# Performance work log

Hardware: AMD Instinct MI355X
Metric: run time of the kernel (lower is better)

Reference implementation:

```python
import math
import jax
import jax.numpy as jnp
from jax import lax
import numpy as np

D_MODEL = 4096
BATCH = 2
SEQ = 8192
DEPTH = 2

EPS = 1e-6
SSD_W = 2048
SSD_HEAD_DIM = 64
SSD_HEADS = SSD_W // SSD_HEAD_DIM
SSD_GROUPS = 8
SSD_STATE = 128
SSD_CONV = 4
SSD_CHUNK = 128
SSD_CONV_DIM = SSD_W + 2 * SSD_GROUPS * SSD_STATE
SWA_W = 1024
SWA_HEAD_DIM = 64
SWA_HEADS = SWA_W // SWA_HEAD_DIM
SWA_KV_HEADS = 4
WINDOW = 128
REL_BUCKETS = 32
REL_MAX_DIST = 128
GLA_W = 1024
GLA_HEADS = 4
GLA_DV = GLA_W // GLA_HEADS
GLA_DK = GLA_DV // 2
GLA_K_TOT = GLA_HEADS * GLA_DK
GLA_RANK = 16
GLA_TAU = 16.0
GLA_CHUNK = 64
D_MIX = SSD_W + SWA_W + GLA_W
D_FF = 11008
FFN_CONV = 3
SPLIT_SIZES = (SSD_W, SSD_CONV_DIM, SSD_HEADS,
               SWA_W, SWA_KV_HEADS * SWA_HEAD_DIM, SWA_KV_HEADS * SWA_HEAD_DIM,
               GLA_K_TOT, GLA_K_TOT, GLA_W, GLA_W, GLA_RANK)
D_IN = sum(SPLIT_SIZES)


def rmsnorm(x, w):
    xf = x.astype(jnp.float32)
    y = xf * lax.rsqrt(jnp.mean(xf * xf, axis=-1, keepdims=True) + EPS)
    return (y * w.astype(jnp.float32)).astype(x.dtype)


def causal_dwconv(x, w, b):
    K = w.shape[0]
    S = x.shape[1]
    xp = jnp.pad(x, ((0, 0), (K - 1, 0), (0, 0)))
    y = b
    for i in range(K):
        y = y + xp[:, i:i + S] * w[i]
    return y


def t5_bucket(dist):
    max_exact = REL_BUCKETS // 2
    d = jnp.maximum(dist.astype(jnp.float32), 1.0)
    large = max_exact + (jnp.log(d / max_exact) / math.log(REL_MAX_DIST / max_exact)
                         * (REL_BUCKETS - max_exact)).astype(jnp.int32)
    large = jnp.minimum(large, REL_BUCKETS - 1)
    return jnp.where(dist < max_exact, dist, large)


def t5_window_bias(rel_bias):
    qi = jnp.arange(WINDOW)[:, None]
    kj = jnp.arange(2 * WINDOW)[None, :]
    dist = jnp.clip(qi + WINDOW - kj, 0, WINDOW - 1)
    b = rel_bias[t5_bucket(dist)]
    b = jnp.transpose(b, (2, 0, 1))
    return b.reshape(SWA_KV_HEADS, SWA_HEADS // SWA_KV_HEADS, WINDOW, 2 * WINDOW).astype(jnp.float32)


def ssd_chunked(x, dt, A, Bm, Cm):
    b, s, h, p = x.shape
    g, n = Bm.shape[2], Bm.shape[3]
    r = h // g
    L = SSD_CHUNK
    c = s // L
    xd = (x * dt[..., None]).reshape(b, c, L, g, r, p)
    a_cs = jnp.cumsum((dt * A).reshape(b, c, L, g, r), axis=2)
    Bc = Bm.reshape(b, c, L, g, n)
    Cc = Cm.reshape(b, c, L, g, n)
    tril = jnp.tril(jnp.ones((L, L), bool))
    seg = a_cs[:, :, :, None] - a_cs[:, :, None, :]
    decay = jnp.exp(jnp.where(tril[:, :, None, None], seg, -jnp.inf))
    cb = jnp.einsum('bclgn,bcsgn->bclsg', Cc, Bc)
    y_diag = jnp.einsum('bclsgr,bcsgrp->bclgrp', cb[..., None] * decay, xd)
    decay_to_end = jnp.exp(a_cs[:, :, -1:] - a_cs)
    states = jnp.einsum('bcsgn,bcsgrp->bcgrpn', Bc, xd * decay_to_end[..., None])
    chunk_decay = jnp.exp(a_cs[:, :, -1])

    def step(hs, inp):
        st, dec = inp
        return hs * dec[..., None, None] + st, hs

    h0 = jnp.zeros((b, g, r, p, n), jnp.float32)
    _, prev = lax.scan(step, h0, (jnp.moveaxis(states, 1, 0), jnp.moveaxis(chunk_decay, 1, 0)))
    prev = jnp.moveaxis(prev, 0, 1)
    y_off = jnp.einsum('bclgn,bcgrpn->bclgrp', Cc, prev) * jnp.exp(a_cs)[..., None]
    return (y_diag + y_off).reshape(b, s, h, p)


def ssd_mixer(z, xbc, dt_raw, conv_w, conv_b, dt_bias, a_log, d_skip, norm_w):
    Bsz, S, _ = z.shape
    f32 = jnp.float32
    xbc = jax.nn.silu(causal_dwconv(xbc, conv_w, conv_b))
    xs, Bm, Cm = jnp.split(xbc, [SSD_W, SSD_W + SSD_GROUPS * SSD_STATE], axis=-1)
    xs = xs.astype(f32).reshape(Bsz, S, SSD_HEADS, SSD_HEAD_DIM)
    Bm = Bm.astype(f32).reshape(Bsz, S, SSD_GROUPS, SSD_STATE)
    Cm = Cm.astype(f32).reshape(Bsz, S, SSD_GROUPS, SSD_STATE)
    dt = jax.nn.softplus(dt_raw.astype(f32) + dt_bias.astype(f32))
    A = -jnp.exp(a_log.astype(f32))
    y = ssd_chunked(xs, dt, A, Bm, Cm) + xs * d_skip.astype(f32)[:, None]
    y = y.reshape(Bsz, S, SSD_W) * jax.nn.silu(z.astype(f32))
    yg = y.reshape(Bsz, S, SSD_GROUPS, SSD_W // SSD_GROUPS)
    yg = yg * lax.rsqrt(jnp.mean(yg * yg, axis=-1, keepdims=True) + EPS)
    return (yg.reshape(Bsz, S, SSD_W) * norm_w.astype(f32)).astype(z.dtype)


def swa_mixer(q, k, v, sinks, bias, norm_w):
    Bsz, S, _ = q.shape
    W = WINDOW
    nb = S // W
    G = SWA_HEADS // SWA_KV_HEADS
    f32 = jnp.float32
    qb = q.reshape(Bsz, nb, W, SWA_KV_HEADS, G, SWA_HEAD_DIM)
    k = k.reshape(Bsz, S, SWA_KV_HEADS, SWA_HEAD_DIM)
    v = v.reshape(Bsz, S, SWA_KV_HEADS, SWA_HEAD_DIM)

    def band(t):
        prev = jnp.pad(t, ((0, 0), (W, 0), (0, 0), (0, 0)))[:, :S]
        shp = (Bsz, nb, W, SWA_KV_HEADS, SWA_HEAD_DIM)
        return jnp.concatenate([prev.reshape(shp), t.reshape(shp)], axis=2)

    kb, vb = band(k), band(v)
    s = jnp.einsum('bnqhgd,bnkhd->bnhgqk', qb, kb).astype(f32) * (SWA_HEAD_DIM ** -0.5) + bias
    qi = jnp.arange(W)[:, None]
    kj = jnp.arange(2 * W)[None, :]
    dist = qi + W - kj
    valid = (dist >= 0) & (dist < W)
    valid_blk = jnp.where((jnp.arange(nb) == 0)[:, None, None], valid & (kj >= W), valid)
    s = jnp.where(valid_blk[None, :, None, None], s, -jnp.inf)
    sk = sinks.astype(f32).reshape(SWA_KV_HEADS, G)[None, None, :, :, None, None]
    m = jnp.maximum(jnp.max(s, axis=-1, keepdims=True), sk)
    p = jnp.exp(s - m)
    p = p / (jnp.sum(p, axis=-1, keepdims=True) + jnp.exp(sk - m))
    o = jnp.einsum('bnhgqk,bnkhd->bnqhgd', p.astype(v.dtype), vb).reshape(Bsz, S, SWA_W)
    return rmsnorm(o, norm_w)


def gla_mixer(q, k, v, g_out, g_lr, w_gate, b_gate, norm_w):
    Bsz, S, _ = q.shape
    L = GLA_CHUNK
    c = S // L
    f32 = jnp.float32
    log_a = jax.nn.log_sigmoid(g_lr.astype(f32) @ w_gate.astype(f32) + b_gate.astype(f32)) / GLA_TAU
    shp_k = (Bsz, c, L, GLA_HEADS, GLA_DK)
    q = q.astype(f32).reshape(shp_k) * (GLA_DK ** -0.5)
    k = k.astype(f32).reshape(shp_k)
    v = v.astype(f32).reshape(Bsz, c, L, GLA_HEADS, GLA_DV)
    b_cum = jnp.cumsum(log_a.reshape(shp_k), axis=2)
    q_dec = q * jnp.exp(b_cum)
    k_inv = k * jnp.exp(-b_cum)
    causal = jnp.tril(jnp.ones((L, L), bool))
    att = jnp.where(causal, jnp.einsum('bclhk,bcshk->bchls', q_dec, k_inv), 0.0)
    o = jnp.einsum('bchls,bcshv->bclhv', att, v)
    k_end = k * jnp.exp(b_cum[:, :, -1:] - b_cum)
    states = jnp.einsum('bcshk,bcshv->bchkv', k_end, v)
    decay = jnp.exp(b_cum[:, :, -1])

    def step(st_c, inp):
        st, dec = inp
        return st_c * dec[..., None] + st, st_c

    s0 = jnp.zeros((Bsz, GLA_HEADS, GLA_DK, GLA_DV), f32)
    _, prev = lax.scan(step, s0, (jnp.moveaxis(states, 1, 0), jnp.moveaxis(decay, 1, 0)))
    prev = jnp.moveaxis(prev, 0, 1)
    o = o + jnp.einsum('bclhk,bchkv->bclhv', q_dec, prev)
    o = o.reshape(Bsz, S, GLA_HEADS, GLA_DV)
    o = o * lax.rsqrt(jnp.mean(o * o, axis=-1, keepdims=True) + EPS) * norm_w.astype(f32)
    o = o.reshape(Bsz, S, GLA_W) * jax.nn.silu(g_out.astype(f32))
    return o.astype(g_out.dtype)


def setup_inputs(seed: int = 0) -> dict:
    key = jax.random.key(seed)
    ks = jax.random.split(key, 24)
    f32 = jnp.float32
    Ld = DEPTH

    def nrm(k, shape, scale):
        return jax.random.normal(k, shape, f32) * scale

    def gain(k, shape):
        return 1.0 + 0.02 * jax.random.normal(k, shape, f32)

    dt0 = jnp.exp(jax.random.uniform(ks[5], (Ld, SSD_HEADS), f32, math.log(1e-3), math.log(1e-1)))
    dt_bias = dt0 + jnp.log(-jnp.expm1(-dt0))
    a_log = jnp.log(jax.random.uniform(ks[6], (Ld, SSD_HEADS), f32, 1.0, 16.0))
    return {
        "x": nrm(ks[0], (BATCH, SEQ, D_MODEL), 1.0),
        "attn_norm": gain(ks[1], (Ld, D_MODEL)),
        "w_in": nrm(ks[2], (Ld, D_MODEL, D_IN), D_MODEL ** -0.5),
        "ssd_conv_w": nrm(ks[3], (Ld, SSD_CONV, SSD_CONV_DIM), SSD_CONV ** -0.5),
        "ssd_conv_b": nrm(ks[4], (Ld, SSD_CONV_DIM), 0.02),
        "ssd_dt_bias": dt_bias,
        "ssd_a_log": a_log,
        "ssd_d": 1.0 + 0.1 * jax.random.normal(ks[7], (Ld, SSD_HEADS), f32),
        "ssd_norm": gain(ks[8], (Ld, SSD_W)),
        "swa_sinks": nrm(ks[9], (Ld, SWA_HEADS), 1.0),
        "swa_norm": gain(ks[10], (Ld, SWA_W)),
        "gla_w_gate": nrm(ks[11], (Ld, GLA_RANK, GLA_K_TOT), GLA_RANK ** -0.5),
        "gla_b_gate": nrm(ks[12], (Ld, GLA_K_TOT), 0.5),
        "gla_norm": gain(ks[13], (Ld, GLA_DV)),
        "w_out": nrm(ks[14], (Ld, D_MIX, D_MODEL), D_MIX ** -0.5),
        "ffn_norm": gain(ks[15], (Ld, D_MODEL)),
        "w_gate": nrm(ks[16], (Ld, D_MODEL, D_FF), D_MODEL ** -0.5),
        "w_up": nrm(ks[17], (Ld, D_MODEL, D_FF), D_MODEL ** -0.5),
        "ffn_conv_w": nrm(ks[18], (Ld, FFN_CONV, D_FF), FFN_CONV ** -0.5),
        "ffn_conv_b": nrm(ks[19], (Ld, D_FF), 0.02),
        "w_down": nrm(ks[20], (Ld, D_FF, D_MODEL), D_FF ** -0.5),
        "rel_bias": nrm(ks[21], (REL_BUCKETS, SWA_HEADS), 0.5),
        "final_norm": gain(ks[22], (D_MODEL,)),
    }


def reference(x, attn_norm, w_in, ssd_conv_w, ssd_conv_b, ssd_dt_bias, ssd_a_log, ssd_d, ssd_norm,
              swa_sinks, swa_norm, gla_w_gate, gla_b_gate, gla_norm, w_out, ffn_norm, w_gate, w_up,
              ffn_conv_w, ffn_conv_b, w_down, rel_bias, final_norm):
    bias = t5_window_bias(rel_bias)
    split_at = [int(i) for i in np.cumsum(SPLIT_SIZES)[:-1]]
    for l in range(DEPTH):
        h = rmsnorm(x, attn_norm[l])
        proj = h @ w_in[l]
        (z, xbc, dt_raw, sq, sk, sv, gq, gk, gv, gg, glr) = jnp.split(proj, split_at, axis=-1)
        y_a = ssd_mixer(z, xbc, dt_raw, ssd_conv_w[l], ssd_conv_b[l], ssd_dt_bias[l],
                        ssd_a_log[l], ssd_d[l], ssd_norm[l])
        y_b = swa_mixer(sq, sk, sv, swa_sinks[l], bias, swa_norm[l])
        y_c = gla_mixer(gq, gk, gv, gg, glr, gla_w_gate[l], gla_b_gate[l], gla_norm[l])
        x = x + jnp.concatenate([y_a, y_b, y_c], axis=-1) @ w_out[l]
        h = rmsnorm(x, ffn_norm[l])
        gate = causal_dwconv(h @ w_gate[l], ffn_conv_w[l], ffn_conv_b[l])
        x = x + (jax.nn.silu(gate) * (h @ w_up[l])) @ w_down[l]
    return rmsnorm(x, final_norm)
```

## Files before the change

### kernel.hip

```cpp
#include <hip/hip_runtime.h>
#include <cstdio>
#include <cstdint>
namespace pg8 {
#define PG8_LAS __attribute__((address_space(3)))
typedef unsigned short bf16_t;
typedef short bf16x8 __attribute__((ext_vector_type(8)));
typedef float f32x4 __attribute__((ext_vector_type(4)));
typedef unsigned u32x4 __attribute__((ext_vector_type(4)));
constexpr int BM = 256, BK = 64, HALF = 128, HTB = HALF * BK * 2  , STAGE_BYTES = 8 * HTB, NXCD = 8, WGM = 8;

__host__ __device__ __forceinline__ int lds_byte(int r, int c) { const int st = (r >> 4) * 2 + (c >> 5), rr = r & 15, cc = c & 31, ob = rr * 64 + cc * 2; return st * 1024 + (ob ^ (((ob >> 9) & 1) << 5)); }
__host__ __device__ __forceinline__ void stage_rc(int b, int& R, int& C) { const int st = b / 1024, sb = b % 1024, swz = sb ^ (((sb >> 9) & 1) << 5); R = (st >> 1) * 16 + swz / 64; C = (st & 1) * 32 + (swz % 64) / 2; }
__host__ __device__ __forceinline__ int perm32(int rho) { const int n = rho >> 4, i = rho & 15; return 8 * (i >> 2) + 4 * n + (i & 3); }

struct Unit { int pm, pn; };
struct Gemm { const bf16_t* A; const bf16_t* Bt; int M, N, K; };

struct StaticOrder {
    int nM, nN, nwg, G, c;
    __host__ __device__ void init(int M, int N, int G_, int c_) { nM = M / BM; nN = N / BM; nwg = nM * nN; G = G_; c = c_; }
    __host__ __device__ bool next(int i, Unit& u) const {
        const long L = (long)i * G + c; if (L >= nwg) return false;
        int wgid = (int)L; { const int q = nwg / NXCD, r = nwg % NXCD, xcd = wgid % NXCD, off = wgid / NXCD; wgid = (xcd < r ? xcd * (q + 1) : r * (q + 1) + (xcd - r) * q) + off; }
        const int nig = WGM * nN, gid = wgid / nig, fm = gid * WGM, gsz = (nM - fm) < WGM ? (nM - fm) : WGM;
        u.pm = fm + ((wgid % nig) % gsz); u.pn = (wgid % nig) / gsz; return true;
    }
    __device__ __forceinline__ void a_ready(const Unit&) const {}
    __device__ __forceinline__ void done(const Unit&) const {}
};

__device__ __forceinline__ unsigned cvt_pk_bf16(float lo, float hi) { unsigned r; asm volatile("v_cvt_pk_bf16_f32 %0, %1, %2" : "=v"(r) : "v"(lo), "v"(hi)); return r; }

struct EpiBf16 {
    static constexpr bool PERM = true, AFTER_DRAIN = false;
    bf16_t* O; int ldc;
    __device__ __forceinline__ void operator()(const f32x4 (&acc)[2][2][4][2], const Unit& u, int wr, int wc, int fr, int fq) const {
        const int row0 = u.pm * BM + wr * 64 + fr; const int col0 = u.pn * BM + wc * 32 + 8 * fq;
#pragma unroll
        for (int ai = 0; ai < 2; ++ai)
#pragma unroll
            for (int m = 0; m < 4; ++m) { bf16_t* rowp = O + (size_t)(row0 + ai * HALF + m * 16) * ldc + col0;
#pragma unroll
                for (int bj = 0; bj < 2; ++bj) { const f32x4 v0 = acc[ai][bj][m][0], v1 = acc[ai][bj][m][1];
                    u32x4 w; w.x = cvt_pk_bf16(v0[0], v0[1]); w.y = cvt_pk_bf16(v0[2], v0[3]); w.z = cvt_pk_bf16(v1[0], v1[1]); w.w = cvt_pk_bf16(v1[2], v1[3]);
                    *(u32x4*)(rowp + bj * HALF) = w; } }
    }
};
template <int CTRL> __device__ __forceinline__ float dpp_old(float old, float v) { return __int_as_float(__builtin_amdgcn_update_dpp(__float_as_int(old), __float_as_int(v), CTRL, 0xf, 0xf, false)); }
struct EpiGateUp {
    static constexpr bool PERM = true, AFTER_DRAIN = false;
    bf16_t* ACT; const float* cw; const float* cb; float* HTG; float* HTU; float* HBG; int dff;
    __device__ __forceinline__ void operator()(const f32x4 (&acc)[2][2][4][2], const Unit& u, int wr, int wc, int fr, int fq) const {
        const int j0 = u.pn * 128 + wc * 32 + 8 * fq;
        float w0[8], w1[8], w2[8], bb[8];
#pragma unroll
        for (int h = 0; h < 2; ++h) { const f32x4 a = *(const f32x4*)(cw + j0 + 4 * h), b = *(const f32x4*)(cw + dff + j0 + 4 * h), c = *(const f32x4*)(cw + 2 * dff + j0 + 4 * h), d = *(const f32x4*)(cb + j0 + 4 * h);
#pragma unroll
            for (int e = 0; e < 4; ++e) { w0[4 * h + e] = a[e]; w1[4 * h + e] = b[e]; w2[4 * h + e] = c[e]; bb[4 * h + e] = d[e]; } }
#pragma unroll
        for (int ai = 0; ai < 2; ++ai) {
            const int rowb = u.pm * BM + ai * HALF + wr * 64; const size_t blk = (size_t)(rowb >> 6);
#pragma unroll
            for (int m = 0; m < 4; ++m) {
                const int row = rowb + 16 * m + fr; float o[8];
#pragma unroll
                for (int n = 0; n < 2; ++n)
#pragma unroll
                    for (int e = 0; e < 4; ++e) { const int k = 4 * n + e; const float g0 = acc[ai][0][m][n][e], up = acc[ai][1][m][n][e]; const float gp = m > 0 ? acc[ai][0][m > 0 ? m - 1 : 0][n][e] : 0.f;
                        const float g1 = dpp_old<0x111>(dpp_old<0x121>(0.f, gp), g0), g2 = dpp_old<0x112>(dpp_old<0x122>(0.f, gp), g0);
                        const float gc = bb[k] + w0[k] * g2 + w1[k] * g1 + w2[k] * g0; o[k] = gc / (1.f + __expf(-gc)) * up; }
                u32x4 w; w.x = cvt_pk_bf16(o[0], o[1]); w.y = cvt_pk_bf16(o[2], o[3]); w.z = cvt_pk_bf16(o[4], o[5]); w.w = cvt_pk_bf16(o[6], o[7]);
                *(u32x4*)(ACT + (size_t)row * dff + j0) = w;
                if (m == 0 && fr < 2) { float* pg = HTG + (blk * 2 + fr) * dff + j0; float* pu = HTU + (blk * 2 + fr) * dff + j0;
                    *(f32x4*)pg = acc[ai][0][0][0]; *(f32x4*)(pg + 4) = acc[ai][0][0][1]; *(f32x4*)pu = acc[ai][1][0][0]; *(f32x4*)(pu + 4) = acc[ai][1][0][1]; }
                if (m == 3 && fr >= 14) { float* pg = HBG + (blk * 2 + (fr - 14)) * dff + j0; *(f32x4*)pg = acc[ai][0][3][0]; *(f32x4*)(pg + 4) = acc[ai][0][3][1]; }
            }
        }
    }
};
struct EpiRes {
    static constexpr bool PERM = false, AFTER_DRAIN = false;
    const float* base; float* out; int ldc;
    __device__ __forceinline__ void operator()(const f32x4 (&acc)[2][2][4][2], const Unit& u, int wr, int wc, int fr, int fq) const {
        const int row0 = u.pm * BM + wr * 64 + fr, col0 = u.pn * BM + wc * 32 + 4 * fq;
#pragma unroll
        for (int ai = 0; ai < 2; ++ai)
#pragma unroll
            for (int m = 0; m < 4; ++m) { const size_t off = (size_t)(row0 + ai * HALF + m * 16) * ldc + col0;
#pragma unroll
                for (int bj = 0; bj < 2; ++bj)
#pragma unroll
                    for (int n = 0; n < 2; ++n) { const f32x4 bs = *(const f32x4*)(base + off + bj * HALF + n * 16); *(f32x4*)(out + off + bj * HALF + n * 16) = bs + acc[ai][bj][m][n]; } }
    }
};
template <class Epi, class Sched, bool ALIGN_EPI = false, bool SP2 = false>
__device__ __forceinline__ void gemm_phase(PG8_LAS unsigned char* lds, const Gemm g, const Sched& S, const Epi& E) {
    const int tid = threadIdx.x, wid = __builtin_amdgcn_readfirstlane(tid >> 6), lane = tid & 63, wr = wid >> 2, wc = wid & 3, fr = lane & 15, fq = lane >> 4;
    const int K = g.K, nt = K / BK;
    unsigned voffA[2], voffB[2];
#pragma unroll
    for (int i = 0; i < 2; ++i) { int R, C; stage_rc(tid * 16 + i * 8192, R, C); const int Rb = Epi::PERM ? ((R & ~31) + perm32(R & 31)) : R;
        voffA[i] = (unsigned)(R * K + C) * 2u; voffB[i] = (unsigned)(Rb * K + C) * 2u; }
    const size_t kstep = (size_t)(BK * 2);
    const size_t hstep = (size_t)HALF * K * 2;
    const size_t tstep = 2 * hstep;
    const unsigned ldsw = (unsigned)wid * 1024u;
    const int aoff = lds_byte(wr * 64 + fr, fq * 8), boff = lds_byte(wc * 32 + fr, fq * 8);
#define PG8_SA(b, h) (((b) * 2 + (h)) * HTB)
#define PG8_SB(b, h) ((4 + (b) * 2 + (h)) * HTB)
#define PG8_STAGE(bufoff, gbase, voff) do { _Pragma("unroll") for (int _i = 0; _i < 2; ++_i) \
        __builtin_amdgcn_global_load_lds((const unsigned*)((const char*)(gbase) + (voff)[_i]), (PG8_LAS unsigned*)(lds + (bufoff) + ldsw + _i * 8192), 16, 0, 0); } while (0)
#define PG8_LDA(dst, b, h) do { _Pragma("unroll") for (int m = 0; m < 4; ++m) _Pragma("unroll") for (int k = 0; k < 2; ++k) dst[m][k] = *(const PG8_LAS bf16x8*)(lds + PG8_SA(b, h) + aoff + m * 2048 + k * 1024); } while (0)
#define PG8_LDB(dst, b, h) do { _Pragma("unroll") for (int n = 0; n < 2; ++n) _Pragma("unroll") for (int k = 0; k < 2; ++k) dst[n][k] = *(const PG8_LAS bf16x8*)(lds + PG8_SB(b, h) + boff + n * 2048 + k * 1024); } while (0)
#define PG8_MMA(ai, bj, At, Bt) do { __builtin_amdgcn_s_setprio(1); _Pragma("unroll") for (int m = 0; m < 4; ++m) _Pragma("unroll") for (int n = 0; n < 2; ++n) _Pragma("unroll") for (int k = 0; k < 2; ++k) \
        acc[ai][bj][m][n] = __builtin_amdgcn_mfma_f32_16x16x32_bf16(Bt[n][k], At[m][k], acc[ai][bj][m][n], 0, 0, 0); __builtin_amdgcn_s_setprio(0); } while (0)
#define PG8_WAIT_V(n) asm volatile("s_waitcnt vmcnt(" #n ")" ::: "memory")
#define PG8_WAIT_L(n) asm volatile("s_waitcnt lgkmcnt(" #n ")" ::: "memory")
#define PG8_BAR __builtin_amdgcn_s_barrier()
#define PG8_SCHED __builtin_amdgcn_sched_barrier(0)
    Unit cur, nxt; int ui = 0;
    if (!S.next(0, cur)) return;
    f32x4 acc[2][2][4][2];
#pragma unroll
    for (int a = 0; a < 2; ++a)
#pragma unroll
        for (int b = 0; b < 2; ++b)
#pragma unroll
            for (int m = 0; m < 4; ++m)
// ... 68 lines not shown
    }
    PG8_WAIT_V(0);
    if constexpr (!ALIGN_EPI) { if (wr == 0) PG8_BAR; }
    PG8_BAR;
    if constexpr (Epi::AFTER_DRAIN) { E.fused(acc, cur, wr, wc, fr, fq, lds, wid, lane); S.done(cur); }
#undef PG8_SA
#undef PG8_SB
#undef PG8_STAGE
#undef PG8_LDA
#undef PG8_LDB
#undef PG8_MMA
#undef PG8_WAIT_V
#undef PG8_WAIT_L
#undef PG8_BAR
#undef PG8_SCHED
}
}

constexpr int NWAVES = 8, NTHR = NWAVES * 64;
constexpr int BATCH = 2, SEQ = 8192, M = BATCH * SEQ, DM = 4096, DEPTH = 2;
constexpr int SSD_W = 2048, SSD_H = 32, SSD_CD = 4096;
constexpr int SWA_W = 1024, SWA_H = 16;
constexpr int GLA_W = 1024, GLA_KT = 512;
constexpr int DFF = 11008, DIN = 10800, DINP = 11008, DGU = 2 * DFF;
constexpr float EPS = 1e-6f;
constexpr int C_Z = 0, C_XBC = 2048, C_DT = 6144, C_SQ = 6176, C_SK = 7200, C_SV = 7456, C_GQ = 7712, C_GK = 8224, C_GV = 8736, C_GG = 9760, C_GLR = 10784;
enum { I_X = 0, I_ATTN_NORM, I_W_IN, I_SSD_CONV_W, I_SSD_CONV_B, I_SSD_DT_BIAS, I_SSD_A_LOG, I_SSD_D, I_SSD_NORM, I_SWA_SINKS, I_SWA_NORM, I_GLA_W_GATE, I_GLA_B_GATE, I_GLA_NORM,
       I_W_OUT, I_FFN_NORM, I_W_GATE, I_W_UP, I_FFN_CONV_W, I_FFN_CONV_B, I_W_DOWN, I_REL_BIAS, I_FINAL_NORM, N_IN };

constexpr size_t MiB = 1u << 20;
constexpr size_t WS_CTL = 0, CTL_ZERO_BYTES = 1 * MiB;
constexpr size_t WS_WIN = 1 * MiB;
constexpr size_t WS_WOUT = 87 * MiB;
constexpr size_t WS_WGU = 119 * MiB;
constexpr size_t WS_WDN = 291 * MiB;
constexpr size_t WS_H = 377 * MiB;
constexpr size_t WS_R = 505 * MiB;
constexpr size_t WS_PROJ = WS_R;
constexpr size_t WS_XBC = WS_R + 344 * MiB;
constexpr size_t WS_QD = WS_R + 472 * MiB;
constexpr size_t WS_KI = WS_R + 488 * MiB;
constexpr size_t WS_DT = WS_R + 520 * MiB;
constexpr size_t WS_ACS = WS_R + 522 * MiB;
constexpr size_t WS_DEC = WS_R + 524 * MiB;
constexpr size_t WS_GDEC = WS_R + 525 * MiB;
constexpr size_t WS_ST = WS_R + 528 * MiB;
constexpr size_t WS_PV = WS_R + 656 * MiB;
constexpr size_t WS_GST = WS_R + 720 * MiB;
constexpr size_t WS_GPV = WS_R + 848 * MiB;
constexpr size_t WS_OSWA = WS_R + 912 * MiB;
constexpr size_t WS_Y = WS_R + 976 * MiB;
constexpr size_t WS_ACT = WS_R + 688 * MiB;
constexpr size_t WS_HTG = WS_R + 1032 * MiB, WS_HTU = WS_R + 1054 * MiB, WS_HBG = WS_R + 1076 * MiB;
constexpr size_t WS_END = WS_R + 1104 * MiB;
static_assert(DEPTH == 2 && (size_t)DINP * DM * 2 == 86 * MiB && (size_t)DGU * DM * 2 == 172 * MiB && (size_t)M * DINP * 2 == 344 * MiB , "ws map");
constexpr int CW_BAR = 4096;

constexpr int RING_BYTES = 131072;
constexpr int MISC_OFF = 147456 - 256;
constexpr int LDS_BYTES = 147456;

#define GAS __attribute__((address_space(1)))
#define LAS __attribute__((address_space(3)))
typedef unsigned short bf16;
typedef unsigned v4u __attribute__((ext_vector_type(4)));
typedef unsigned v2u __attribute__((ext_vector_type(2)));
typedef float f32x4 __attribute__((ext_vector_type(4)));
typedef GAS unsigned gu32;
#define RLX_AGENT __ATOMIC_RELAXED, __HIP_MEMORY_SCOPE_AGENT
#define LDS_WAIT() asm volatile("s_waitcnt lgkmcnt(0)" ::: "memory")
__device__ __forceinline__ unsigned f2bf(float f) { unsigned u = __builtin_bit_cast(unsigned, f); return (u + 0x7fffu + ((u >> 16) & 1u)) >> 16; }
__device__ __forceinline__ unsigned pk2(float lo, float hi) { return f2bf(lo) | (f2bf(hi) << 16); }
__device__ __forceinline__ float bflo(unsigned w) { return __uint_as_float(w << 16); }
__device__ __forceinline__ float bfhi(unsigned w) { return __uint_as_float(w & 0xffff0000u); }
__device__ __forceinline__ float bf1(bf16 h) { return __uint_as_float((unsigned)h << 16); }
__device__ __forceinline__ float silu_f(float x) { return x / (1.f + __expf(-x)); }
__device__ __forceinline__ float wave_sum(float v) {
#pragma unroll
    for (int o = 1; o < 64; o <<= 1) v += __shfl_xor(v, o);
    return v;
}
template <int CTRL> __device__ __forceinline__ float dpp_f(float v) { return __int_as_float(__builtin_amdgcn_update_dpp(0, __float_as_int(v), CTRL, 0xf, 0xf, false)); }
__device__ __forceinline__ float row16_sum(float v) { v += dpp_f<0xB1>(v); v += dpp_f<0x4E>(v); v += dpp_f<0x124>(v); v += dpp_f<0x128>(v); return v; }
__device__ __forceinline__ float pair_sum(float v) { return v + dpp_f<0xB1>(v); }
#define XB_TMO      128
#define XB_XCNT(j)  (256  + 64 * (j))
#define XB_XSUB(j)  (1280 + 64 * (j))
#define XB_XGEN(j)  (2304 + 64 * (j))
#define XB_TOP      3328
#define XB_TOPGEN   3392
#define XCD_BAR_WORDS 3456
#define XB_SPIN_CAP (1u << 18)

__device__ __forceinline__ unsigned xb_ld(unsigned* p)              { return __hip_atomic_load(p, __ATOMIC_RELAXED, __HIP_MEMORY_SCOPE_AGENT); }
__device__ __forceinline__ unsigned xb_add(unsigned* p, unsigned v) { return __hip_atomic_fetch_add(p, v, __ATOMIC_RELAXED, __HIP_MEMORY_SCOPE_AGENT); }
__device__ __forceinline__ unsigned xb_xcc_id() { return (unsigned)__builtin_amdgcn_s_getreg((3 << 11) | 20) & 0xFu; }
#define XB_SPIN(cond, bar) do { unsigned _sp = 0; while (cond) { __builtin_amdgcn_s_sleep(1); \
    if ((++_sp & 255u) == 0u) { if (xb_ld(&(bar)[XB_TMO])) break; if (_sp > XB_SPIN_CAP) { atomicAdd(&(bar)[XB_TMO], 1u); break; } } } } while (0)

struct XcdBarrier {
    unsigned* bar; unsigned x;
    volatile LAS unsigned* st;
};

__device__ __forceinline__ XcdBarrier xcd_barrier_post(unsigned* bar, volatile LAS unsigned* st) {
    XcdBarrier b; b.bar = bar; b.x = xb_xcc_id(); b.st = st;
    if (threadIdx.x == 0) (void)xb_add(&bar[XB_XCNT(b.x)], 1u);
// ... 180 lines not shown
            float mx = sink;
#pragma unroll
            for (int kt = 0; kt < 10; ++kt)
#pragma unroll
                for (int r = 0; r < 4; ++r) { const int dist = c + 128 - 16 * kt - 4 * hq - r; const int s = q0 - 128 + j0 + 16 * kt + 4 * hq + r;
                    const bool valid = (dist >= 0) && (dist < 128) && (s >= 0);
                    const float sc = valid ? sacc[kt][r] * 0.125f + tb[head * 192 + dist + 32] : -1e30f;
                    sacc[kt][r] = sc; mx = fmaxf(mx, sc); }
            mx = xmax4(mx); float sum = 0.f;
#pragma unroll
            for (int kt = 0; kt < 10; ++kt)
#pragma unroll
                for (int r = 0; r < 4; ++r) { const float p = __expf(sacc[kt][r] - mx); sacc[kt][r] = p; sum += p; }
            sum = xsum4(sum); const float inv = 1.f / (sum + __expf(sink - mx));
            f32x4 oacc[4];
#pragma unroll
            for (int dt = 0; dt < 4; ++dt) oacc[dt] = (f32x4){0.f, 0.f, 0.f, 0.f};
#pragma unroll
            for (int ks = 0; ks < 5; ++ks) { const bf16x8 pf = pack8(sacc[2 * ks], sacc[2 * ks + 1]);
#pragma unroll
                for (int dt = 0; dt < 4; ++dt) oacc[dt] = mfma16(trfrag(Vimg, SWA_VSTRIDE, j0 + 32 * ks + 4 * hq, j0 + 32 * ks + 16 + 4 * hq, 16 * dt, lane), pf, oacc[dt]); }
            float sq = 0.f; float* op = OSWA + (size_t)(b * SEQ + q0 + j0 + c) * SWA_W + head * 64 + 4 * hq;
#pragma unroll
            for (int dt = 0; dt < 4; ++dt) { const f32x4 o = oacc[dt] * inv; sq += (o.x * o.x + o.y * o.y) + (o.z * o.z + o.w * o.w); *(GAS f32x4*)(op + 16 * dt) = o; }
            if (qt == 0) ssq0 += sq; else ssq1 += sq;
        }
    }
    ssq0 = xsum4(ssq0); ssq1 = xsum4(ssq1);
    if (hq == 0) { ssqx[w * 32 + c] = ssq0; ssqx[w * 32 + 16 + c] = ssq1; }
    asm volatile("s_waitcnt vmcnt(0)" ::: "memory");
    __syncthreads();
    const float* swa_norm = C.in[I_SWA_NORM] + (size_t)l * SWA_W;
#pragma nounroll
    for (int qt = 0; qt < 2; ++qt) { const int qi = 16 * qt + c;
        const float tot = ssqx[(qhalf + 0) * 32 + qi] + ssqx[(qhalf + 2) * 32 + qi] + ssqx[(qhalf + 4) * 32 + qi] + ssqx[(qhalf + 6) * 32 + qi];
        const float rstd = 1.f / sqrtf(tot * (1.f / 1024.f) + EPS);
        const size_t row = (size_t)(b * SEQ + q0 + 32 * qhalf + qi);
#pragma unroll
        for (int kvh = 0; kvh < 4; ++kvh)
#pragma unroll
            for (int dt = 0; dt < 4; ++dt) { const int col = (kvh * 4 + g) * 64 + 16 * dt + 4 * hq; const f32x4 o = *(const GAS f32x4*)(OSWA + row * SWA_W + col); const f32x4 gn = *(const GAS f32x4*)(swa_norm + col);
                v2u ow; ow.x = pk2(o.x * rstd * gn.x, o.y * rstd * gn.y); ow.y = pk2(o.z * rstd * gn.z, o.w * rstd * gn.w); *(GAS v2u*)(Y + row * DM + 2048 + col) = ow; } }
}

constexpr int N_SWA_UNITS = BATCH * (SEQ / 64);

constexpr int SSD_L = 128, SSD_NC = SEQ / SSD_L, GLA_L = 64, GLA_NC = SEQ / GLA_L;
constexpr int N_SSD_CU = BATCH * SSD_NC * 8, N_GLA_CU = BATCH * GLA_NC * 4;
constexpr int XI_STRIDE = 528, BI_STRIDE = 272;

__device__ __forceinline__ void prep_phase(Ctx& C, int l) {
    const bf16* PROJ = (const bf16*)(C.ws + WS_PROJ); bf16* XBC = (bf16*)(C.ws + WS_XBC);
    const int tid = C.tid, lane = C.lane;
    { const int gw = C.bid * NWAVES + C.wave;
      if ((gw & 15) == 0 && (gw >> 4) < BATCH * SSD_NC && lane < SSD_H) {
          const int bc = gw >> 4; const size_t row0 = (size_t)bc * SSD_L;
          float* DT = (float*)(C.ws + WS_DT); float* ACS = (float*)(C.ws + WS_ACS); float* DEC = (float*)(C.ws + WS_DEC);
          const float dtb = C.in[I_SSD_DT_BIAS][l * SSD_H + lane], Ah = -expf(C.in[I_SSD_A_LOG][l * SSD_H + lane]);
          float cs = 0.f;
#pragma unroll 8
          for (int s = 0; s < SSD_L; ++s) { const float xr = bf1(PROJ[(row0 + s) * DINP + C_DT + lane]) + dtb; const float dt = xr > 20.f ? xr : log1pf(expf(xr)); cs += dt * Ah;
              DT[(row0 + s) * SSD_H + lane] = dt; ACS[(row0 + s) * SSD_H + lane] = cs; }
          DEC[bc * SSD_H + lane] = expf(cs);
      } }
    { const float* conv_w = C.in[I_SSD_CONV_W] + (size_t)l * 4 * SSD_CD; const float* conv_b = C.in[I_SSD_CONV_B] + (size_t)l * SSD_CD;
      constexpr int NIT = (M / 16) * 512;
      for (int it = C.bid * NTHR + tid; it < NIT; it += C.G * NTHR) {
          const int cg = it & 511, rb = it >> 9, c0 = 8 * cg, t0 = 16 * rb;
          float wv[4][8], bb[8];
#pragma unroll
          for (int i = 0; i < 4; ++i) { const f32x4 a = *(const GAS f32x4*)(conv_w + i * SSD_CD + c0), b2 = *(const GAS f32x4*)(conv_w + i * SSD_CD + c0 + 4);
              wv[i][0] = a.x; wv[i][1] = a.y; wv[i][2] = a.z; wv[i][3] = a.w; wv[i][4] = b2.x; wv[i][5] = b2.y; wv[i][6] = b2.z; wv[i][7] = b2.w; }
          { const f32x4 a = *(const GAS f32x4*)(conv_b + c0), b2 = *(const GAS f32x4*)(conv_b + c0 + 4); bb[0] = a.x; bb[1] = a.y; bb[2] = a.z; bb[3] = a.w; bb[4] = b2.x; bb[5] = b2.y; bb[6] = b2.z; bb[7] = b2.w; }
          float x0[8], x1[8], x2[8];
          const bool first = (t0 % SEQ) == 0;
          { v4u r0 = (v4u){0u, 0u, 0u, 0u}, r1 = r0, r2 = r0;
            if (!first) { r0 = *(const GAS v4u*)(PROJ + (size_t)(t0 - 3) * DINP + C_XBC + c0); r1 = *(const GAS v4u*)(PROJ + (size_t)(t0 - 2) * DINP + C_XBC + c0); r2 = *(const GAS v4u*)(PROJ + (size_t)(t0 - 1) * DINP + C_XBC + c0); }
            x0[0] = bflo(r0.x); x0[1] = bfhi(r0.x); x0[2] = bflo(r0.y); x0[3] = bfhi(r0.y); x0[4] = bflo(r0.z); x0[5] = bfhi(r0.z); x0[6] = bflo(r0.w); x0[7] = bfhi(r0.w);
            x1[0] = bflo(r1.x); x1[1] = bfhi(r1.x); x1[2] = bflo(r1.y); x1[3] = bfhi(r1.y); x1[4] = bflo(r1.z); x1[5] = bfhi(r1.z); x1[6] = bflo(r1.w); x1[7] = bfhi(r1.w);
            x2[0] = bflo(r2.x); x2[1] = bfhi(r2.x); x2[2] = bflo(r2.y); x2[3] = bfhi(r2.y); x2[4] = bflo(r2.z); x2[5] = bfhi(r2.z); x2[6] = bflo(r2.w); x2[7] = bfhi(r2.w); }
#pragma unroll 4
          for (int r = 0; r < 16; ++r) {
              const v4u rw = *(const GAS v4u*)(PROJ + (size_t)(t0 + r) * DINP + C_XBC + c0);
              float x3[8], o[8];
              x3[0] = bflo(rw.x); x3[1] = bfhi(rw.x); x3[2] = bflo(rw.y); x3[3] = bfhi(rw.y); x3[4] = bflo(rw.z); x3[5] = bfhi(rw.z); x3[6] = bflo(rw.w); x3[7] = bfhi(rw.w);
#pragma unroll
              for (int e = 0; e < 8; ++e) { const float a = bb[e] + wv[0][e] * x0[e] + wv[1][e] * x1[e] + wv[2][e] * x2[e] + wv[3][e] * x3[e]; o[e] = silu_f(a); x0[e] = x1[e]; x1[e] = x2[e]; x2[e] = x3[e]; }
              v4u ow; ow.x = pk2(o[0], o[1]); ow.y = pk2(o[2], o[3]); ow.z = pk2(o[4], o[5]); ow.w = pk2(o[6], o[7]);
              *(GAS v4u*)(XBC + (size_t)(t0 + r) * SSD_CD + c0) = ow;
          }
      } }
    { LAS float* glr = (LAS float*)C.lds;
      bf16* QD = (bf16*)(C.ws + WS_QD); bf16* KI = (bf16*)(C.ws + WS_KI); float* GDEC = (float*)(C.ws + WS_GDEC);
      const float* w_gate = C.in[I_GLA_W_GATE] + (size_t)l * 16 * GLA_KT; const float bgv = C.in[I_GLA_B_GATE][l * GLA_KT + tid];
      float wg[16];
#pragma unroll
      for (int r = 0; r < 16; ++r) wg[r] = w_gate[r * GLA_KT + tid];
      for (int ck = C.bid; ck < BATCH * GLA_NC; ck += C.G) {
          const size_t row0 = (size_t)ck * GLA_L;
          __syncthreads();
          if (tid < 128) { const int t = tid >> 1, hf = tid & 1; const v4u r = *(const GAS v4u*)(PROJ + (row0 + t) * DINP + C_GLR + 8 * hf);
              *(LAS f32x4*)(glr + t * 16 + 8 * hf) = (f32x4){bflo(r.x), bfhi(r.x), bflo(r.y), bfhi(r.y)}; *(LAS f32x4*)(glr + t * 16 + 8 * hf + 4) = (f32x4){bflo(r.z), bfhi(r.z), bflo(r.w), bfhi(r.w)}; }
          __syncthreads();
          float cum = 0.f;
#pragma unroll 8
          for (int t = 0; t < GLA_L; ++t) {
              const float qv = bf1(PROJ[(row0 + t) * DINP + C_GQ + tid]), kv = bf1(PROJ[(row0 + t) * DINP + C_GK + tid]);
              float z = bgv;
#pragma unroll
              for (int r4 = 0; r4 < 4; ++r4) { const f32x4 gv = *(const LAS f32x4*)(glr + t * 16 + 4 * r4); z += gv.x * wg[4 * r4] + gv.y * wg[4 * r4 + 1] + gv.z * wg[4 * r4 + 2] + gv.w * wg[4 * r4 + 3]; }
              const float ls = fminf(z, 0.f) - __logf(1.f + __expf(-fabsf(z))); cum += ls * 0.0625f;
              QD[(row0 + t) * GLA_KT + tid] = (bf16)f2bf(qv * 0.08838834764831845f * __expf(cum)); KI[(row0 + t) * GLA_KT + tid] = (bf16)f2bf(kv * __expf(-cum));
          }
          GDEC[(size_t)ck * GLA_KT + tid] = __expf(cum);
      } }
}

__device__ __forceinline__ void gla_c1_unit(Ctx& C, int unit) {
    const int h = unit & 3, ck = unit >> 2; const size_t row0 = (size_t)ck * GLA_L;
    const int tid = C.tid, lane = C.lane, w = C.wave, c = lane & 15, hq = lane >> 4;
    LAS unsigned char* KEimg = C.lds; LAS unsigned char* Vimg = C.lds + 64 * BI_STRIDE;
    const bf16* PROJ = (const bf16*)(C.ws + WS_PROJ); const bf16* KI = (const bf16*)(C.ws + WS_KI); const float* GDEC = (const float*)(C.ws + WS_GDEC); bf16* GST = (bf16*)(C.ws + WS_GST);
    __syncthreads();
    { const int cg = tid & 15; const f32x4 d0 = *(const GAS f32x4*)(GDEC + (size_t)ck * GLA_KT + h * 128 + 8 * cg), d1 = *(const GAS f32x4*)(GDEC + (size_t)ck * GLA_KT + h * 128 + 8 * cg + 4);
#pragma unroll
      for (int it = 0; it < 2; ++it) { const int t = (tid + NTHR * it) >> 4; const v4u r = *(const GAS v4u*)(KI + (row0 + t) * GLA_KT + h * 128 + 8 * cg);
          v4u o; o.x = pk2(bflo(r.x) * d0.x, bfhi(r.x) * d0.y); o.y = pk2(bflo(r.y) * d0.z, bfhi(r.y) * d0.w); o.z = pk2(bflo(r.z) * d1.x, bfhi(r.z) * d1.y); o.w = pk2(bflo(r.w) * d1.z, bfhi(r.w) * d1.w);
          *(LAS v4u*)(KEimg + t * BI_STRIDE + 16 * cg) = o; } }
#pragma unroll
    for (int it = 0; it < 4; ++it) { const int idx = tid + NTHR * it, t = idx >> 5, cg = idx & 31; *(LAS v4u*)(Vimg + t * XI_STRIDE + 16 * cg) = *(const GAS v4u*)(PROJ + (row0 + t) * DINP + C_GV + h * 256 + 8 * cg); }
    __syncthreads();
    f32x4 acc[16];
#pragma unroll
    for (int nt = 0; nt < 16; ++nt) acc[nt] = (f32x4){0.f, 0.f, 0.f, 0.f};
#pragma unroll
    for (int ks = 0; ks < 2; ++ks) { const bf16x8 af = trfrag(KEimg, BI_STRIDE, 32 * ks + 8 * hq, 32 * ks + 8 * hq + 4, 16 * w, lane);
#pragma unroll
        for (int nt = 0; nt < 16; ++nt) acc[nt] = mfma16(af, trfrag(Vimg, XI_STRIDE, 32 * ks + 8 * hq, 32 * ks + 8 * hq + 4, 16 * nt, lane), acc[nt]); }
    bf16* gp = GST + (size_t)unit * 32768 + 16 * w + 4 * hq;
#pragma unroll
    for (int nt = 0; nt < 16; ++nt) { v2u o; o.x = pk2(acc[nt].x, acc[nt].y); o.y = pk2(acc[nt].z, acc[nt].w); *(GAS v2u*)(gp + (size_t)(16 * nt + c) * 128) = o; }
}

// ... 202 lines not shown
    for (int u = C.bid; u < N_SWA_UNITS; u += C.G) swa_unit_mfma(C, l, u);
}
__device__ __forceinline__ void mix_c3_phase(Ctx& C, int l) {
    for (int u = C.bid; u < N_SSD_CU; u += C.G) ssd_c3_unit(C, l, u);
    for (int u = C.bid; u < N_GLA_CU; u += C.G) gla_c3_unit(C, l, u);
}

__device__ __forceinline__ void act_fixup_phase(Ctx& C, int l) {
    bf16* ACT = (bf16*)(C.ws + WS_ACT); const float* HTG = (const float*)(C.ws + WS_HTG); const float* HTU = (const float*)(C.ws + WS_HTU); const float* HBG = (const float*)(C.ws + WS_HBG);
    const float* cw = C.in[I_FFN_CONV_W] + (size_t)l * 3 * DFF; const float* cb = C.in[I_FFN_CONV_B] + (size_t)l * DFF;
    constexpr int NC4 = DFF / 4, NIT = (M / 64) * 2 * NC4;
    for (int it = C.bid * NTHR + C.tid; it < NIT; it += C.G * NTHR) {
        const int c4 = it % NC4, ri = it / NC4, i = ri & 1, blk = ri >> 1, c0 = 4 * c4; const bool first = (blk % (SEQ / 64)) == 0;
        const f32x4 z4 = (f32x4){0.f, 0.f, 0.f, 0.f};
        const f32x4 g0 = *(const GAS f32x4*)(HTG + ((size_t)blk * 2 + i) * DFF + c0), up = *(const GAS f32x4*)(HTU + ((size_t)blk * 2 + i) * DFF + c0);
        const f32x4 pb1 = first ? z4 : *(const GAS f32x4*)(HBG + ((size_t)(blk - 1) * 2 + 1) * DFF + c0), pb0 = first ? z4 : *(const GAS f32x4*)(HBG + ((size_t)(blk - 1) * 2 + 0) * DFF + c0);
        const f32x4 g1 = i ? *(const GAS f32x4*)(HTG + ((size_t)blk * 2 + 0) * DFF + c0) : pb1, g2 = i ? pb1 : pb0;
        const f32x4 w0 = *(const GAS f32x4*)(cw + c0), w1 = *(const GAS f32x4*)(cw + DFF + c0), w2 = *(const GAS f32x4*)(cw + 2 * DFF + c0), bb = *(const GAS f32x4*)(cb + c0);
        f32x4 o;
#pragma unroll
        for (int e = 0; e < 4; ++e) { const float gc = bb[e] + w0[e] * g2[e] + w1[e] * g1[e] + w2[e] * g0[e]; o[e] = silu_f(gc) * up[e]; }
        v2u ow; ow.x = pk2(o.x, o.y); ow.y = pk2(o.z, o.w); *(GAS v2u*)(ACT + (size_t)(64 * blk + i) * DFF + c0) = ow;
    }
}

constexpr int PH_PER_LAYER = 11, PH_FINAL = DEPTH * PH_PER_LAYER, N_PHASES = PH_FINAL + 1;
#ifndef MK_ONE_LAUNCH
#define MK_ONE_LAUNCH 1
#endif
__global__ void __launch_bounds__(NTHR, 2) fwd_kernel(Args args) {
    extern __shared__ __attribute__((aligned(16))) unsigned char lds[];
    Ctx C;
    C.lds = (LAS unsigned char*)lds;
    C.tid = threadIdx.x; C.lane = C.tid & 63; C.wave = __builtin_amdgcn_readfirstlane(C.tid >> 6);
    C.G = gridDim.x; C.bid = blockIdx.x;
    C.in = args.in; C.out = args.out; C.ws = args.ws;
    volatile LAS unsigned* MISC = (volatile LAS unsigned*)(C.lds + MISC_OFF);
    for (int u = C.tid; u < (LDS_BYTES - MISC_OFF) / 4; u += NTHR) ((LAS unsigned*)(C.lds + MISC_OFF))[u] = 0u;
    __syncthreads();
    gu32* ctl = (gu32*)(args.ws + WS_CTL);
    XcdBarrier bar = xcd_barrier_post((unsigned*)(ctl + CW_BAR) + args.li * XCD_BAR_WORDS, MISC + 8);
    const int lo = args.ph_lo, hi = args.ph_hi;
#define IN(k) (lo <= (k) && (k) < hi)
#define SEAM(k) do { if (IN(k) && IN((k) + 1)) xcd_barrier(bar); } while (0)
    float* xres = args.out;
    bf16* H = (bf16*)(args.ws + WS_H);
#define LAYER_BODY(l) do { \
        const int pb = l * PH_PER_LAYER; \
        const float* xin = (l == 0) ? args.in[I_X] : (const float*)xres; \
        if (IN(pb + 0)) { convert_weights(C, l); rmsnorm_phase(C, xin, args.in[I_ATTN_NORM] + (size_t)l * DM, H); } \
        SEAM(pb + 0); \
        if (IN(pb + 1)) { \
            pg8::Gemm g{H, (const bf16*)(args.ws + WS_WIN), M, DINP, DM}; pg8::StaticOrder S; S.init(M, DINP, C.G, C.bid); \
            pg8::EpiBf16 E{(bf16*)(args.ws + WS_PROJ), DINP}; \
            pg8::gemm_phase<pg8::EpiBf16, pg8::StaticOrder, true, true>(C.lds, g, S, E); \
        } \
        SEAM(pb + 1); \
        if (IN(pb + 2)) prep_phase(C, l); \
        SEAM(pb + 2); \
        if (IN(pb + 3)) mix_c1_phase(C, l); \
        SEAM(pb + 3); \
        if (IN(pb + 4)) scan_phase(C); \
        SEAM(pb + 4); \
        if (IN(pb + 5)) mix_c3_phase(C, l); \
        SEAM(pb + 5); \
        if (IN(pb + 6)) { \
            pg8::Gemm g{(const bf16*)(args.ws + WS_Y), (const bf16*)(args.ws + WS_WOUT), M, DM, DM}; pg8::StaticOrder S; S.init(M, DM, C.G, C.bid); \
            pg8::EpiRes E{xin, xres, DM}; \
            pg8::gemm_phase<pg8::EpiRes, pg8::StaticOrder, true, true>(C.lds, g, S, E); \
        } \
        SEAM(pb + 6); \
        if (IN(pb + 7)) rmsnorm_phase(C, xres, args.in[I_FFN_NORM] + (size_t)l * DM, H); \
        SEAM(pb + 7); \
        if (IN(pb + 8)) { \
            pg8::Gemm g{H, (const bf16*)(args.ws + WS_WGU), M, DGU, DM}; pg8::StaticOrder S; S.init(M, DGU, C.G, C.bid); \
            pg8::EpiGateUp E{(bf16*)(args.ws + WS_ACT), args.in[I_FFN_CONV_W] + (size_t)l * 3 * DFF, args.in[I_FFN_CONV_B] + (size_t)l * DFF, (float*)(args.ws + WS_HTG), (float*)(args.ws + WS_HTU), (float*)(args.ws + WS_HBG), DFF}; \
            pg8::gemm_phase<pg8::EpiGateUp, pg8::StaticOrder, true, true>(C.lds, g, S, E); \
        } \
        SEAM(pb + 8); \
        if (IN(pb + 9)) act_fixup_phase(C, l); \
        SEAM(pb + 9); \
        if (IN(pb + 10)) { \
            pg8::Gemm g{(const bf16*)(args.ws + WS_ACT), (const bf16*)(args.ws + WS_WDN), M, DM, DFF}; pg8::StaticOrder S; S.init(M, DM, C.G, C.bid); \
            pg8::EpiRes E{xres, xres, DM}; \
            pg8::gemm_phase<pg8::EpiRes, pg8::StaticOrder, true, true>(C.lds, g, S, E); \
        } \
        SEAM(pb + 10); \
     \
    } while (0)
    LAYER_BODY(0);
    LAYER_BODY(1);
#undef LAYER_BODY
    if (IN(PH_FINAL)) final_norm_phase(C, xres, args.in[I_FINAL_NORM]);
#undef IN
#undef SEAM
}

extern "C" void kernel_launch(void* const* d_in, const int* in_sizes, int n_in, void* d_out, int out_size, void* d_ws, size_t ws_size, hipStream_t stream) {
    static int grid = 0;
    if (grid == 0) {
        if (n_in != N_IN || out_size != M * DM || ws_size < WS_END) { fprintf(stderr, "kernel_launch: unexpected shapes (n_in %d, out %d, ws %zu < %zu)\n", n_in, out_size, ws_size, (size_t)WS_END); grid = -1; return; }
        int dev = 0, cus = 0, per_cu = 0;
        if (hipGetDevice(&dev) != hipSuccess || hipDeviceGetAttribute(&cus, hipDeviceAttributeMultiprocessorCount, dev) != hipSuccess) { grid = -1; return; }
        if (hipFuncSetAttribute((const void*)fwd_kernel, hipFuncAttributeMaxDynamicSharedMemorySize, LDS_BYTES) != hipSuccess) { fprintf(stderr, "kernel_launch: hipFuncSetAttribute failed\n"); grid = -1; return; }
        if (hipOccupancyMaxActiveBlocksPerMultiprocessor(&per_cu, (const void*)fwd_kernel, NTHR, LDS_BYTES) != hipSuccess || per_cu < 1) { fprintf(stderr, "kernel_launch: occupancy query says %d\n", per_cu); (void)hipGetLastError(); grid = -1; return; }
        grid = cus;
    }
    if (grid < 0) return;
// ... 13 lines not shown
```

Measured before the change: 12.28 ms.

## Fuse SSD causal depthwise conv and SiLU into input-projection GEMM epilogue

```diff
diff --git a/kernel.hip b/kernel.hip
--- a/kernel.hip
+++ b/kernel.hip
@@ -74,6 +74,55 @@
                 if (m == 0 && fr < 2) { float* pg = HTG + (blk * 2 + fr) * dff + j0; float* pu = HTU + (blk * 2 + fr) * dff + j0;
                     *(f32x4*)pg = acc[ai][0][0][0]; *(f32x4*)(pg + 4) = acc[ai][0][0][1]; *(f32x4*)pu = acc[ai][1][0][0]; *(f32x4*)(pu + 4) = acc[ai][1][0][1]; }
                 if (m == 3 && fr >= 14) { float* pg = HBG + (blk * 2 + (fr - 14)) * dff + j0; *(f32x4*)pg = acc[ai][0][3][0]; *(f32x4*)(pg + 4) = acc[ai][0][3][1]; }
+            }
+        }
+    }
+};
+struct EpiProjConv {
+    static constexpr bool PERM = true, AFTER_DRAIN = false;
+    bf16_t* O; int ldc; bf16_t* XBC; const float* cw; const float* cb; float* HT; float* HB;
+    __device__ __forceinline__ void operator()(const f32x4 (&acc)[2][2][4][2], const Unit& u, int wr, int wc, int fr, int fq) const {
+        if (u.pn < 8 || u.pn >= 24) {
+            const int row0 = u.pm * BM + wr * 64 + fr; const int col0 = u.pn * BM + wc * 32 + 8 * fq;
+#pragma unroll
+            for (int ai = 0; ai < 2; ++ai)
+#pragma unroll
+                for (int m = 0; m < 4; ++m) { bf16_t* rowp = O + (size_t)(row0 + ai * HALF + m * 16) * ldc + col0;
+#pragma unroll
+                    for (int bj = 0; bj < 2; ++bj) { const f32x4 v0 = acc[ai][bj][m][0], v1 = acc[ai][bj][m][1];
+                        u32x4 w; w.x = cvt_pk_bf16(v0[0], v0[1]); w.y = cvt_pk_bf16(v0[2], v0[3]); w.z = cvt_pk_bf16(v1[0], v1[1]); w.w = cvt_pk_bf16(v1[2], v1[3]);
+                        *(u32x4*)(rowp + bj * HALF) = w; } }
+            return;
+        }
+#pragma unroll
+        for (int bj = 0; bj < 2; ++bj) {
+            const int c0 = (u.pn - 8) * BM + bj * HALF + wc * 32 + 8 * fq;
+            float wv[4][8], bb[8];
+#pragma unroll
+            for (int h = 0; h < 2; ++h) { const f32x4 d = *(const f32x4*)(cb + c0 + 4 * h);
+#pragma unroll
+                for (int e = 0; e < 4; ++e) bb[4 * h + e] = d[e];
+#pragma unroll
+                for (int i = 0; i < 4; ++i) { const f32x4 a = *(const f32x4*)(cw + i * 4096 + c0 + 4 * h);
+#pragma unroll
+                    for (int e = 0; e < 4; ++e) wv[i][4 * h + e] = a[e]; } }
+#pragma unroll
+            for (int ai = 0; ai < 2; ++ai) {
+                const int rowb = u.pm * BM + ai * HALF + wr * 64; const size_t blk = (size_t)(rowb >> 6);
+#pragma unroll
+                for (int m = 0; m < 4; ++m) {
+                    const int row = rowb + 16 * m + fr; float o[8];
+#pragma unroll
+                    for (int n = 0; n < 2; ++n)
+#pragma unroll
+                        for (int e = 0; e < 4; ++e) { const int k = 4 * n + e; const float x0 = acc[ai][bj][m][n][e]; const float xp = m > 0 ? acc[ai][bj][m > 0 ? m - 1 : 0][n][e] : 0.f;
+                            const float x1 = dpp_old<0x111>(dpp_old<0x121>(0.f, xp), x0), x2 = dpp_old<0x112>(dpp_old<0x122>(0.f, xp), x0), x3 = dpp_old<0x113>(dpp_old<0x123>(0.f, xp), x0);
+                            const float a = bb[k] + wv[0][k] * x3 + wv[1][k] * x2 + wv[2][k] * x1 + wv[3][k] * x0; o[k] = a / (1.f + __expf(-a)); }
+                    u32x4 w; w.x = cvt_pk_bf16(o[0], o[1]); w.y = cvt_pk_bf16(o[2], o[3]); w.z = cvt_pk_bf16(o[4], o[5]); w.w = cvt_pk_bf16(o[6], o[7]);
+                    *(u32x4*)(XBC + (size_t)row * 4096 + c0) = w;
+                    if (m == 0 && fr < 3) { float* p = HT + (blk * 3 + fr) * 4096 + c0; *(f32x4*)p = acc[ai][bj][0][0]; *(f32x4*)(p + 4) = acc[ai][bj][0][1]; }
+                    if (m == 3 && fr >= 13) { float* p = HB + (blk * 3 + (fr - 13)) * 4096 + c0; *(f32x4*)p = acc[ai][bj][3][0]; *(f32x4*)(p + 4) = acc[ai][bj][3][1]; }
+                }
             }
         }
     }
@@ -248,7 +297,8 @@
 constexpr size_t WS_Y = WS_R + 976 * MiB;
 constexpr size_t WS_ACT = WS_R + 688 * MiB;
 constexpr size_t WS_HTG = WS_R + 1032 * MiB, WS_HTU = WS_R + 1054 * MiB, WS_HBG = WS_R + 1076 * MiB;
-constexpr size_t WS_END = WS_R + 1104 * MiB;
+constexpr size_t WS_XHT = WS_R + 504 * MiB, WS_XHB = WS_R + 1104 * MiB;
+constexpr size_t WS_END = WS_R + 1120 * MiB;
 static_assert(DEPTH == 2 && (size_t)DINP * DM * 2 == 86 * MiB && (size_t)DGU * DM * 2 == 172 * MiB && (size_t)M * DINP * 2 == 344 * MiB , "ws map");
 constexpr int CW_BAR = 4096;
 
@@ -535,8 +585,8 @@
 __device__ __forceinline__ void prep_phase(Ctx& C, int l) {
     const bf16* PROJ = (const bf16*)(C.ws + WS_PROJ); bf16* XBC = (bf16*)(C.ws + WS_XBC);
     const int tid = C.tid, lane = C.lane;
-    { const int gw = C.bid * NWAVES + C.wave;
-      if ((gw & 15) == 0 && (gw >> 4) < BATCH * SSD_NC && lane < SSD_H) {
+    { const int gw0 = C.bid * NWAVES + C.wave;
+      for (int gw = gw0; gw < BATCH * SSD_NC * 16; gw += C.G * NWAVES) if ((gw & 15) == 0 && lane < SSD_H) {
           const int bc = gw >> 4; const size_t row0 = (size_t)bc * SSD_L;
           float* DT = (float*)(C.ws + WS_DT); float* ACS = (float*)(C.ws + WS_ACS); float* DEC = (float*)(C.ws + WS_DEC);
           const float dtb = C.in[I_SSD_DT_BIAS][l * SSD_H + lane], Ah = -expf(C.in[I_SSD_A_LOG][l * SSD_H + lane]);
@@ -547,31 +597,19 @@
           DEC[bc * SSD_H + lane] = expf(cs);
       } }
     { const float* conv_w = C.in[I_SSD_CONV_W] + (size_t)l * 4 * SSD_CD; const float* conv_b = C.in[I_SSD_CONV_B] + (size_t)l * SSD_CD;
-      constexpr int NIT = (M / 16) * 512;
+      const float* HT = (const float*)(C.ws + WS_XHT); const float* HB = (const float*)(C.ws + WS_XHB);
+      constexpr int NIT = (M / 64) * 3 * 1024;
       for (int it = C.bid * NTHR + tid; it < NIT; it += C.G * NTHR) {
-          const int cg = it & 511, rb = it >> 9, c0 = 8 * cg, t0 = 16 * rb;
-          float wv[4][8], bb[8];
-#pragma unroll
-          for (int i = 0; i < 4; ++i) { const f32x4 a = *(const GAS f32x4*)(conv_w + i * SSD_CD + c0), b2 = *(const GAS f32x4*)(conv_w + i * SSD_CD + c0 + 4);
-              wv[i][0] = a.x; wv[i][1] = a.y; wv[i][2] = a.z; wv[i][3] = a.w; wv[i][4] = b2.x; wv[i][5] = b2.y; wv[i][6] = b2.z; wv[i][7] = b2.w; }
-          { const f32x4 a = *(const GAS f32x4*)(conv_b + c0), b2 = *(const GAS f32x4*)(conv_b + c0 + 4); bb[0] = a.x; bb[1] = a.y; bb[2] = a.z; bb[3] = a.w; bb[4] = b2.x; bb[5] = b2.y; bb[6] = b2.z; bb[7] = b2.w; }
-          float x0[8], x1[8], x2[8];
-          const bool first = (t0 % SEQ) == 0;
-          { v4u r0 = (v4u){0u, 0u, 0u, 0u}, r1 = r0, r2 = r0;
-            if (!first) { r0 = *(const GAS v4u*)(PROJ + (size_t)(t0 - 3) * DINP + C_XBC + c0); r1 = *(const GAS v4u*)(PROJ + (size_t)(t0 - 2) * DINP + C_XBC + c0); r2 = *(const GAS v4u*)(PROJ + (size_t)(t0 - 1) * DINP + C_XBC + c0); }
-            x0[0] = bflo(r0.x); x0[1] = bfhi(r0.x); x0[2] = bflo(r0.y); x0[3] = bfhi(r0.y); x0[4] = bflo(r0.z); x0[5] = bfhi(r0.z); x0[6] = bflo(r0.w); x0[7] = bfhi(r0.w);
-            x1[0] = bflo(r1.x); x1[1] = bfhi(r1.x); x1[2] = bflo(r1.y); x1[3] = bfhi(r1.y); x1[4] = bflo(r1.z); x1[5] = bfhi(r1.z); x1[6] = bflo(r1.w); x1[7] = bfhi(r1.w);
-            x2[0] = bflo(r2.x); x2[1] = bfhi(r2.x); x2[2] = bflo(r2.y); x2[3] = bfhi(r2.y); x2[4] = bflo(r2.z); x2[5] = bfhi(r2.z); x2[6] = bflo(r2.w); x2[7] = bfhi(r2.w); }
-#pragma unroll 4
-          for (int r = 0; r < 16; ++r) {
-              const v4u rw = *(const GAS v4u*)(PROJ + (size_t)(t0 + r) * DINP + C_XBC + c0);
-              float x3[8], o[8];
-              x3[0] = bflo(rw.x); x3[1] = bfhi(rw.x); x3[2] = bflo(rw.y); x3[3] = bfhi(rw.y); x3[4] = bflo(rw.z); x3[5] = bfhi(rw.z); x3[6] = bflo(rw.w); x3[7] = bfhi(rw.w);
-#pragma unroll
-              for (int e = 0; e < 8; ++e) { const float a = bb[e] + wv[0][e] * x0[e] + wv[1][e] * x1[e] + wv[2][e] * x2[e] + wv[3][e] * x3[e]; o[e] = silu_f(a); x0[e] = x1[e]; x1[e] = x2[e]; x2[e] = x3[e]; }
-              v4u ow; ow.x = pk2(o[0], o[1]); ow.y = pk2(o[2], o[3]); ow.z = pk2(o[4], o[5]); ow.w = pk2(o[6], o[7]);
-              *(GAS v4u*)(XBC + (size_t)(t0 + r) * SSD_CD + c0) = ow;
-          }
+          const int c4 = it & 1023, ri = it >> 10, i = ri % 3, blk = ri / 3, c0 = 4 * c4; const bool first = (blk % (SEQ / 64)) == 0;
+          f32x4 sq[6]; const f32x4 z4 = (f32x4){0.f, 0.f, 0.f, 0.f};
+#pragma unroll
+          for (int j = 0; j < 3; ++j) { sq[j] = first ? z4 : *(const GAS f32x4*)(HB + ((size_t)(blk - 1) * 3 + j) * 4096 + c0); sq[3 + j] = *(const GAS f32x4*)(HT + ((size_t)blk * 3 + j) * 4096 + c0); }
+          const f32x4 x3 = i == 0 ? sq[0] : (i == 1 ? sq[1] : sq[2]), x2 = i == 0 ? sq[1] : (i == 1 ? sq[2] : sq[3]), x1 = i == 0 ? sq[2] : (i == 1 ? sq[3] : sq[4]), x0 = i == 0 ? sq[3] : (i == 1 ? sq[4] : sq[5]);
+          const f32x4 w0 = *(const GAS f32x4*)(conv_w + c0), w1 = *(const GAS f32x4*)(conv_w + 4096 + c0), w2 = *(const GAS f32x4*)(conv_w + 2 * 4096 + c0), w3 = *(const GAS f32x4*)(conv_w + 3 * 4096 + c0), bb = *(const GAS f32x4*)(conv_b + c0);
+          f32x4 o;
+#pragma unroll
+          for (int e = 0; e < 4; ++e) o[e] = silu_f(bb[e] + w0[e] * x3[e] + w1[e] * x2[e] + w2[e] * x1[e] + w3[e] * x0[e]);
+          v2u ow; ow.x = pk2(o.x, o.y); ow.y = pk2(o.z, o.w); *(GAS v2u*)(XBC + (size_t)(64 * blk + i) * SSD_CD + c0) = ow;
       } }
     { LAS float* glr = (LAS float*)C.lds;
       bf16* QD = (bf16*)(C.ws + WS_QD); bf16* KI = (bf16*)(C.ws + WS_KI); float* GDEC = (float*)(C.ws + WS_GDEC);
@@ -880,8 +918,8 @@
         SEAM(pb + 0); \
         if (IN(pb + 1)) { \
             pg8::Gemm g{H, (const bf16*)(args.ws + WS_WIN), M, DINP, DM}; pg8::StaticOrder S; S.init(M, DINP, C.G, C.bid); \
-            pg8::EpiBf16 E{(bf16*)(args.ws + WS_PROJ), DINP}; \
-            pg8::gemm_phase<pg8::EpiBf16, pg8::StaticOrder, true, true>(C.lds, g, S, E); \
+            pg8::EpiProjConv E{(bf16*)(args.ws + WS_PROJ), DINP, (bf16*)(args.ws + WS_XBC), args.in[I_SSD_CONV_W] + (size_t)l * 4 * SSD_CD, args.in[I_SSD_CONV_B] + (size_t)l * SSD_CD, (float*)(args.ws + WS_XHT), (float*)(args.ws + WS_XHB)}; \
+            pg8::gemm_phase<pg8::EpiProjConv, pg8::StaticOrder, true, true>(C.lds, g, S, E); \
         } \
         SEAM(pb + 1); \
         if (IN(pb + 2)) prep_phase(C, l); \
```

New measurement: 12.26 ms. About the same (-0.2%).
